# Kernel optimization log

Measured on AMD Instinct MI355X. Metric: run time of the kernel, lower is better.

The kernel has to match this reference:

```python
"""One inference step of a 1-layer hybrid streaming encoder (parallel head groups, Hymba-style).

Per layer: adaLN(c)-modulated RMSNorm -> ONE combined input projection whose columns are split between
  * forgetting-attention heads (FoX): q, k, v (8 heads x 64) and 8 per-head forget-gate logits
  * a short gated convolution group (LFM2 style): gates B, C and input u (512 channels = 8 groups x 64)
Each group's output is RMS-normalised, the two are concatenated and mapped by ONE output projection,
then an adaLN-gated residual add; then an adaLN-modulated squared-ReLU MLP; final adaLN RMSNorm.

Inputs:
  x_prompt (BATCH, SEQ, D_MODEL), x_sample (DEC_BATCH, DEC_SEQ, D_MODEL)
  cache_k, cache_v (DEPTH, DEC_BATCH, PAST_LEN, N_ATT_HEADS, HEAD_DIM)
  cache_logf       (DEPTH, DEC_BATCH, PAST_LEN, N_ATT_HEADS)   per-row log forget values
  cache_conv       (DEPTH, DEC_BATCH, CONV_WIDTH-1, CONV_DIM)  last conv input rows
  c_prompt (BATCH, D_MODEL), c_sample (DEC_BATCH, D_MODEL)      conditioning vectors
  weights (leading DEPTH axis for per-layer arrays)
Returns the tuple:
  (y_prompt (BATCH, SEQ, D_MODEL), y_sample (DEC_BATCH, DEC_SEQ, D_MODEL),
   new_k_prompt (DEPTH, BATCH, SEQ, H, HD), new_v_prompt (DEPTH, BATCH, SEQ, H, HD),
   new_logf_prompt (DEPTH, BATCH, SEQ, H), new_conv_prompt (DEPTH, BATCH, CONV_WIDTH-1, CONV_DIM),
   new_k_sample (DEPTH, DEC_BATCH, DEC_SEQ, H, HD), new_v_sample (DEPTH, DEC_BATCH, DEC_SEQ, H, HD),
   new_logf_sample (DEPTH, DEC_BATCH, DEC_SEQ, H), new_conv_sample (DEPTH, DEC_BATCH, CONV_WIDTH-1, CONV_DIM))
"""
import jax, jax.numpy as jnp
from jax import lax

D_MODEL = 1024
BATCH = 16
SEQ = 4096
DEPTH = 1
DEC_BATCH = 8
DEC_SEQ = 16
PAST_LEN = 4096

N_ATT_HEADS = 8
HEAD_DIM = 64
ATT_DIM = N_ATT_HEADS * HEAD_DIM
N_CONV_GROUPS = 8
CONV_DIM = N_CONV_GROUPS * HEAD_DIM
CONV_WIDTH = 3
D_FF = 4 * D_MODEL
Q_BLOCK = 128
NORM_EPS = 1e-6
PROJ_DIM = 3 * ATT_DIM + N_ATT_HEADS + 3 * CONV_DIM
ATT_SCALE = HEAD_DIM ** -0.5


def rmsnorm(x, g):
    xf = x.astype(jnp.float32)
    y = xf * lax.rsqrt(jnp.mean(xf * xf, axis=-1, keepdims=True) + NORM_EPS)
    return (y * g.astype(jnp.float32)).astype(x.dtype)


def modulate(h, shift, scale):
    return h * (1 + scale[:, None, :]) + shift[:, None, :]


def to_heads(t):
    return t.reshape(t.shape[:-1] + (N_ATT_HEADS, HEAD_DIM))


def mix_inputs(h, w_in, b_f):
    p = h @ w_in
    cuts = [ATT_DIM, 2 * ATT_DIM, 3 * ATT_DIM, 3 * ATT_DIM + N_ATT_HEADS,
            3 * ATT_DIM + N_ATT_HEADS + CONV_DIM, 3 * ATT_DIM + N_ATT_HEADS + 2 * CONV_DIM]
    q, k, v, fl, bg, cg, u = jnp.split(p, cuts, axis=-1)
    logf = jax.nn.log_sigmoid(fl.astype(jnp.float32) + b_f.astype(jnp.float32))
    return to_heads(q), to_heads(k), to_heads(v), logf, bg, cg * u


def fox_prompt(q, k, v, logf):
    B, S = q.shape[0], q.shape[1]
    nb = S // Q_BLOCK
    F = jnp.cumsum(logf, axis=1)
    Fk = F.transpose(0, 2, 1)[:, :, None, :]
    qb = q.reshape(B, nb, Q_BLOCK, N_ATT_HEADS, HEAD_DIM).transpose(1, 0, 2, 3, 4)
    Fqb = F.reshape(B, nb, Q_BLOCK, N_ATT_HEADS).transpose(1, 0, 3, 2)
    kpos = jnp.arange(S)

    def block(args):
        qi, fqi, bi = args
        s = jnp.einsum('bqhd,bkhd->bhqk', qi, k, preferred_element_type=jnp.float32) * ATT_SCALE
        s = s + fqi[..., None] - Fk
        qpos = bi * Q_BLOCK + jnp.arange(Q_BLOCK)
        s = jnp.where(kpos[None, :] <= qpos[:, None], s, -jnp.inf)
        p = jax.nn.softmax(s, axis=-1)
        return jnp.einsum('bhqk,bkhd->bqhd', p.astype(v.dtype), v)

    o = lax.map(block, (qb, Fqb, jnp.arange(nb)))
    return o.transpose(1, 0, 2, 3, 4).reshape(B, S, ATT_DIM)


def fox_sample(q, k, v, logf, ck, cv, clogf):
    B, T = q.shape[0], q.shape[1]
    P = ck.shape[1]
    k_all = jnp.concatenate([ck.astype(k.dtype), k], axis=1)
    v_all = jnp.concatenate([cv.astype(v.dtype), v], axis=1)
    F = jnp.cumsum(jnp.concatenate([clogf.astype(jnp.float32), logf], axis=1), axis=1)
    Fq = F[:, P:].transpose(0, 2, 1)[..., None]
    Fk = F.transpose(0, 2, 1)[:, :, None, :]
    s = jnp.einsum('bqhd,bkhd->bhqk', q, k_all, preferred_element_type=jnp.float32) * ATT_SCALE
    s = s + Fq - Fk
    mask = jnp.arange(P + T)[None, :] <= (P + jnp.arange(T))[:, None]
    s = jnp.where(mask, s, -jnp.inf)
    p = jax.nn.softmax(s, axis=-1)
    o = jnp.einsum('bhqk,bkhd->bqhd', p.astype(v_all.dtype), v_all)
    return o.reshape(B, T, ATT_DIM)


def short_conv(u, prev, w_conv):
    ue = jnp.concatenate([prev.astype(u.dtype), u], axis=1)
    y = lax.conv_general_dilated(ue, w_conv[:, None, :].astype(u.dtype), window_strides=(1,),
                                 padding='VALID', dimension_numbers=('NWC', 'WIO', 'NWC'),
                                 feature_group_count=CONV_DIM)
    return y, ue[:, -(CONV_WIDTH - 1):]


def run_layer(x, c, w_ada, b_ada, g1, g2, w_in, b_f, w_conv, g_att, g_conv, w_out, w_up, w_down,
              attend, conv_prev):
    sh1, sc1, gt1, sh2, sc2, gt2 = jnp.split(jax.nn.silu(c) @ w_ada + b_ada, 6, axis=-1)
    h = modulate(rmsnorm(x, g1), sh1, sc1)
    q, k, v, logf, bg, u = mix_inputs(h, w_in, b_f)
    att = attend(q, k, v, logf)
    cv, conv_state = short_conv(u, conv_prev, w_conv)
    merged = jnp.concatenate([rmsnorm(att, g_att), rmsnorm(bg * cv, g_conv)], axis=-1)
    x = x + gt1[:, None, :] * (merged @ w_out)
    h = modulate(rmsnorm(x, g2), sh2, sc2)
    x = x + gt2[:, None, :] * (jnp.square(jax.nn.relu(h @ w_up)) @ w_down)
    return x, k, v, logf, conv_state


def setup_inputs(seed: int = 0) -> dict:
    key = jax.random.key(seed)
    ks = jax.random.split(key, 24)

    def nrm(k, shape, scale=1.0):
        return jax.random.normal(k, shape, jnp.float32) * scale

    return {
        'x_prompt': nrm(ks[0], (BATCH, SEQ, D_MODEL)),
        'x_sample': nrm(ks[1], (DEC_BATCH, DEC_SEQ, D_MODEL)),
        'cache_k': nrm(ks[2], (DEPTH, DEC_BATCH, PAST_LEN, N_ATT_HEADS, HEAD_DIM)),
        'cache_v': nrm(ks[3], (DEPTH, DEC_BATCH, PAST_LEN, N_ATT_HEADS, HEAD_DIM)),
        'cache_logf': jax.nn.log_sigmoid(3.0 + nrm(ks[4], (DEPTH, DEC_BATCH, PAST_LEN, N_ATT_HEADS))),
        'cache_conv': nrm(ks[5], (DEPTH, DEC_BATCH, CONV_WIDTH - 1, CONV_DIM), 0.5),
        'c_prompt': nrm(ks[6], (BATCH, D_MODEL)),
        'c_sample': nrm(ks[7], (DEC_BATCH, D_MODEL)),
        'w_ada': nrm(ks[8], (DEPTH, D_MODEL, 6 * D_MODEL), 0.2 * D_MODEL ** -0.5),
        'b_ada': nrm(ks[9], (DEPTH, 6 * D_MODEL), 0.01),
        'g_norm1': 1.0 + nrm(ks[10], (DEPTH, D_MODEL), 0.05),
        'g_norm2': 1.0 + nrm(ks[11], (DEPTH, D_MODEL), 0.05),
        'w_in': nrm(ks[12], (DEPTH, D_MODEL, PROJ_DIM), D_MODEL ** -0.5),
        'b_f': 3.0 + nrm(ks[13], (DEPTH, N_ATT_HEADS), 0.5),
        'w_conv': nrm(ks[14], (DEPTH, CONV_WIDTH, CONV_DIM), CONV_WIDTH ** -0.5),
        'g_attn_out': 1.0 + nrm(ks[15], (DEPTH, ATT_DIM), 0.05),
        'g_conv_out': 1.0 + nrm(ks[16], (DEPTH, CONV_DIM), 0.05),
        'w_out': nrm(ks[17], (DEPTH, D_MODEL, D_MODEL), D_MODEL ** -0.5),
        'w_up': nrm(ks[18], (DEPTH, D_MODEL, D_FF), D_MODEL ** -0.5),
        'w_down': nrm(ks[19], (DEPTH, D_FF, D_MODEL), D_FF ** -0.5),
        'w_ada_final': nrm(ks[20], (D_MODEL, 2 * D_MODEL), 0.2 * D_MODEL ** -0.5),
        'b_ada_final': nrm(ks[21], (2 * D_MODEL,), 0.01),
        'g_final': 1.0 + nrm(ks[22], (D_MODEL,), 0.05),
    }


def reference(x_prompt, x_sample, cache_k, cache_v, cache_logf, cache_conv, c_prompt, c_sample,
              w_ada, b_ada, g_norm1, g_norm2, w_in, b_f, w_conv, g_attn_out, g_conv_out, w_out,
              w_up, w_down, w_ada_final, b_ada_final, g_final):
    xp, xs = x_prompt, x_sample
    kp, vp, lp, cp = [], [], [], []
    ksl, vsl, lsl, csl = [], [], [], []
    for l in range(DEPTH):
        lw = (w_ada[l], b_ada[l], g_norm1[l], g_norm2[l], w_in[l], b_f[l], w_conv[l],
              g_attn_out[l], g_conv_out[l], w_out[l], w_up[l], w_down[l])
        prev0 = jnp.zeros((xp.shape[0], CONV_WIDTH - 1, CONV_DIM), xp.dtype)
        xp, k1, v1, f1, s1 = run_layer(xp, c_prompt, *lw, fox_prompt, prev0)
        ck, cv, cf = cache_k[l], cache_v[l], cache_logf[l]
        attend_s = lambda q, k, v, f, ck=ck, cv=cv, cf=cf: fox_sample(q, k, v, f, ck, cv, cf)
        xs, k2, v2, f2, s2 = run_layer(xs, c_sample, *lw, attend_s, cache_conv[l])
        kp.append(k1); vp.append(v1); lp.append(f1); cp.append(s1)
        ksl.append(k2); vsl.append(v2); lsl.append(f2); csl.append(s2)

    def final(x, c):
        sh, sc = jnp.split(jax.nn.silu(c) @ w_ada_final + b_ada_final, 2, axis=-1)
        return modulate(rmsnorm(x, g_final), sh, sc)

    y_prompt = final(xp, c_prompt)
    y_sample = final(xs, c_sample)
    return (y_prompt, y_sample,
            jnp.stack(kp), jnp.stack(vp), jnp.stack(lp), jnp.stack(cp),
            jnp.stack(ksl), jnp.stack(vsl), jnp.stack(lsl), jnp.stack(csl))
```

## Files before the change

kernel.hip:

```cpp
#include <hip/hip_runtime.h>
#include <hip/hip_cooperative_groups.h>
#include <cstdio>
#include <cstdint>
#include <cmath>
namespace cg = cooperative_groups;

constexpr int MP = 65536;
constexpr int MS = 128;
constexpr int MPAD = 65792;
constexpr int DMODEL = 1024, FFD = 4096, NIN = 3072, PROJ = 3080;
constexpr float NORM_EPS = 1e-6f;
constexpr float LOG2E = 1.4426950408889634f;
constexpr float QSCALE = 0.125f * 1.4426950408889634f;
constexpr size_t O_YP = 0, O_YS = 67108864, O_KP = 67239936, O_VP = 100794368, O_LP = 134348800, O_CP = 134873088,
                 O_KS = 134889472, O_VS = 134955008, O_LS = 135020544, O_CS = 135021568;
constexpr size_t MiB = 1u << 20;
constexpr size_t WS_WIN = 0, WS_WOUT = 6 * MiB, WS_WUP = 8 * MiB, WS_WDN = 16 * MiB;
constexpr size_t WS_MOD = 24 * MiB, WS_MODF = 24 * MiB + 640 * 1024, WS_GM2 = 24 * MiB + 896 * 1024, WS_BU = 25 * MiB;
constexpr size_t WS_SST = 25 * MiB + 512 * 1024;
constexpr size_t WS_FS = 26 * MiB, WS_FSS = 28 * MiB, WS_PART = 30 * MiB, WS_SS = 32 * MiB;
constexpr size_t WS_R1 = 40 * MiB;
constexpr size_t R1_XN = WS_R1, R1_Q = WS_R1 + (size_t)MPAD * 2048;
constexpr size_t BUF512 = (size_t)MPAD * 512;
constexpr size_t WS_X1 = WS_R1 + 514 * MiB;
// ... 23 lines not shown
        const long L = (long)i * G + c; if (L >= nwg) return false;
        int wgid = (int)L; { const int q = nwg / NXCD, r = nwg % NXCD, xcd = wgid % NXCD, off = wgid / NXCD; wgid = (xcd < r ? xcd * (q + 1) : r * (q + 1) + (xcd - r) * q) + off; }
        const int nig = WGM * nN, gid = wgid / nig, fm = gid * WGM, gsz = (nM - fm) < WGM ? (nM - fm) : WGM;
        u.pm = fm + ((wgid % nig) % gsz); u.pn = (wgid % nig) / gsz; return true;
    }
    __device__ __forceinline__ void a_ready(const Unit&) const {}
    __device__ __forceinline__ void done(const Unit&) const {}
};

__device__ __forceinline__ unsigned cvt_pk_bf16(float lo, float hi) { unsigned r; asm volatile("v_cvt_pk_bf16_f32 %0, %1, %2" : "=v"(r) : "v"(lo), "v"(hi)); return r; }
typedef float f32x2 __attribute__((ext_vector_type(2)));
__device__ __forceinline__ u32x4 pack8(const f32x4 v0, const f32x4 v1) { u32x4 w; w.x = cvt_pk_bf16(v0[0], v0[1]); w.y = cvt_pk_bf16(v0[2], v0[3]); w.z = cvt_pk_bf16(v1[0], v1[1]); w.w = cvt_pk_bf16(v1[2], v1[3]); return w; }
__device__ __forceinline__ float sumsq4(const f32x4 v) { return (v[0] * v[0] + v[1] * v[1]) + (v[2] * v[2] + v[3] * v[3]); }

struct EpiIn {
    static constexpr bool PERM = true, AFTER_DRAIN = false;
    bf16_t* QB; float* out;
    __device__ __forceinline__ void operator()(const f32x4 (&acc)[2][2][4][2], const Unit& u, int wr, int wc, int fr, int fq) const {
        const int t = u.pn >> 1;
        bf16_t* base = QB + (size_t)t * BUF512;
        const int col0 = (u.pn & 1) * 256 + wc * 32 + 8 * fq;
        const float sc = (t == 0) ? QSCALE : 1.f;
        const bool kv = (t == 1 || t == 2);
        float* fp = out + (t == 1 ? O_KP : O_VP); float* fs = out + (t == 1 ? O_KS : O_VS);
        const int row0 = u.pm * BM + wr * 64 + fr;
#pragma unroll
        for (int ai = 0; ai < 2; ++ai)
#pragma unroll
            for (int m = 0; m < 4; ++m) {
                const int row = row0 + ai * HALF + m * 16;
                bf16_t* rowp = base + (size_t)row * 512 + col0;
                float* fo = nullptr;
                if (kv) { if (row < MP) fo = fp + (size_t)row * 512 + col0; else if (row < MP + MS) fo = fs + (size_t)(row - MP) * 512 + col0; }
#pragma unroll
                for (int bj = 0; bj < 2; ++bj) {
                    const f32x4 v0 = acc[ai][bj][m][0] * sc, v1 = acc[ai][bj][m][1] * sc;
                    *(u32x4*)(rowp + bj * HALF) = pack8(v0, v1);
                    if (fo) { *(f32x4*)(fo + bj * HALF) = v0; *(f32x4*)(fo + bj * HALF + 4) = v1; }
                }
            }
    }
};
struct EpiOut {
    static constexpr bool PERM = true, AFTER_DRAIN = false;
    const float* xp; const float* xs; const float* mod; const float* gm2; float* X1; bf16_t* A2; float* SS;
    __device__ __forceinline__ void operator()(const f32x4 (&acc)[2][2][4][2], const Unit& u, int wr, int wc, int fr, int fq) const {
        const int col0 = u.pn * BM + wc * 32 + 8 * fq;
        const int row0 = u.pm * BM + wr * 64 + fr;
#pragma unroll
        for (int ai = 0; ai < 2; ++ai) {
            if (u.pm == 256 && ai == 1) continue;
#pragma unroll
            for (int m = 0; m < 4; ++m) {
                const int row = row0 + ai * HALF + m * 16;
                const int mr = (u.pm < 256) ? (u.pm >> 4) : 16 + 4 * wr + m;
                const float* xr = (row < MP) ? xp + (size_t)row * 1024 : xs + (size_t)(row - MP) * 1024;
                const float* gt = mod + (size_t)mr * 6144 + 2048; const float* gm = gm2 + (size_t)mr * 1024;
                float s = 0.f;
#pragma unroll
                for (int bj = 0; bj < 2; ++bj) {
                    const int c = col0 + bj * HALF;
                    const f32x4 xa = *(const f32x4*)(xr + c), xb = *(const f32x4*)(xr + c + 4);
                    const f32x4 ga = *(const f32x4*)(gt + c), gb = *(const f32x4*)(gt + c + 4);
                    const f32x4 ma = *(const f32x4*)(gm + c), mb = *(const f32x4*)(gm + c + 4);
                    const f32x4 r0 = xa + ga * acc[ai][bj][m][0], r1 = xb + gb * acc[ai][bj][m][1];
                    *(f32x4*)(X1 + (size_t)row * 1024 + c) = r0; *(f32x4*)(X1 + (size_t)row * 1024 + c + 4) = r1;
                    s += sumsq4(r0) + sumsq4(r1);
                    *(u32x4*)(A2 + (size_t)row * 1024 + c) = pack8(r0 * ma, r1 * mb);
                }
                s += __shfl_xor(s, 16); s += __shfl_xor(s, 32);
                if (fq == 0) SS[(size_t)row * 16 + u.pn * 4 + wc] = s;
            }
        }
    }
};
struct EpiUp {
    static constexpr bool PERM = true, AFTER_DRAIN = false;
    const float* SS; const float* BU; bf16_t* H;
    __device__ __forceinline__ void operator()(const f32x4 (&acc)[2][2][4][2], const Unit& u, int wr, int wc, int fr, int fq) const {
        const int col0 = u.pn * BM + wc * 32 + 8 * fq;
        const int row0 = u.pm * BM + wr * 64 + fr;
#pragma unroll
        for (int ai = 0; ai < 2; ++ai)
#pragma unroll
            for (int m = 0; m < 4; ++m) {
                const int row = row0 + ai * HALF + m * 16;
                const int mr = (u.pm < 256) ? (u.pm >> 4) : (ai == 0 ? 16 + 4 * wr + m : 16);
                const f32x4* sp = (const f32x4*)(SS + (size_t)row * 16);
                const f32x4 s4 = (sp[0] + sp[1]) + (sp[2] + sp[3]);
                const float rstd = 1.0f / sqrtf(((s4[0] + s4[1]) + (s4[2] + s4[3])) * (1.0f / 1024.0f) + NORM_EPS);
                const float* bu = BU + (size_t)mr * 4096;
#pragma unroll
                for (int bj = 0; bj < 2; ++bj) {
                    const int c = col0 + bj * HALF;
                    const f32x4 b0 = *(const f32x4*)(bu + c), b1 = *(const f32x4*)(bu + c + 4);
                    f32x4 v0 = acc[ai][bj][m][0] * rstd + b0, v1 = acc[ai][bj][m][1] * rstd + b1;
#pragma unroll
                    for (int j = 0; j < 4; ++j) { const float a = fmaxf(v0[j], 0.f), b = fmaxf(v1[j], 0.f); v0[j] = a * a; v1[j] = b * b; }
                    *(u32x4*)(H + (size_t)row * 4096 + c) = pack8(v0, v1);
                }
            }
    }
};
struct EpiDown {
    static constexpr bool PERM = true, AFTER_DRAIN = false;
    const float* mod; float* X1;
    __device__ __forceinline__ void operator()(const f32x4 (&acc)[2][2][4][2], const Unit& u, int wr, int wc, int fr, int fq) const {
        const int col0 = u.pn * BM + wc * 32 + 8 * fq;
        const int row0 = u.pm * BM + wr * 64 + fr;
#pragma unroll
        for (int ai = 0; ai < 2; ++ai) {
            if (u.pm == 256 && ai == 1) continue;
#pragma unroll
            for (int m = 0; m < 4; ++m) {
                const int row = row0 + ai * HALF + m * 16;
                const int mr = (u.pm < 256) ? (u.pm >> 4) : 16 + 4 * wr + m;
                const float* gt = mod + (size_t)mr * 6144 + 5120;
                float* xr = X1 + (size_t)row * 1024;
#pragma unroll
                for (int bj = 0; bj < 2; ++bj) {
                    const int c = col0 + bj * HALF;
                    const f32x4 xa = *(const f32x4*)(xr + c), xb = *(const f32x4*)(xr + c + 4);
                    const f32x4 ga = *(const f32x4*)(gt + c), gb = *(const f32x4*)(gt + c + 4);
                    *(f32x4*)(xr + c) = xa + ga * acc[ai][bj][m][0]; *(f32x4*)(xr + c + 4) = xb + gb * acc[ai][bj][m][1];
                }
            }
        }
    }
};

template <class Epi, class Sched, bool ALIGN_EPI = false, bool SP2 = false>
__device__ __forceinline__ void gemm_phase(PG8_LAS unsigned char* lds, const Gemm g, const Sched& S, const Epi& E) {
    int tid_ = threadIdx.x; asm volatile("" : "+v"(tid_));
    const int tid = tid_, wid = __builtin_amdgcn_readfirstlane(tid >> 6), lane = tid & 63, wr = wid >> 2, wc = wid & 3, fr = lane & 15, fq = lane >> 4;
    const int K = g.K, nt = K / BK;
    unsigned voffA[2], voffB[2];
#pragma unroll
    for (int i = 0; i < 2; ++i) { int R, C; stage_rc(tid * 16 + i * 8192, R, C); const int Rb = Epi::PERM ? ((R & ~31) + perm32(R & 31)) : R;
        voffA[i] = (unsigned)(R * K + C) * 2u; voffB[i] = (unsigned)(Rb * K + C) * 2u; }
    const size_t kstep = (size_t)(BK * 2);
    const size_t hstep = (size_t)HALF * K * 2;
    const size_t tstep = 2 * hstep;
    const unsigned ldsw = (unsigned)wid * 1024u;
    const int aoff = lds_byte(wr * 64 + fr, fq * 8), boff = lds_byte(wc * 32 + fr, fq * 8);
#define PG8_SA(b, h) (((b) * 2 + (h)) * HTB)
#define PG8_SB(b, h) ((4 + (b) * 2 + (h)) * HTB)
#define PG8_STAGE(bufoff, gbase, voff) do { _Pragma("unroll") for (int _i = 0; _i < 2; ++_i) \
        __builtin_amdgcn_global_load_lds((const unsigned*)((const char*)(gbase) + (voff)[_i]), (PG8_LAS unsigned*)(lds + (bufoff) + ldsw + _i * 8192), 16, 0, 0); } while (0)
#define PG8_LDA(dst, b, h) do { _Pragma("unroll") for (int m = 0; m < 4; ++m) _Pragma("unroll") for (int k = 0; k < 2; ++k) dst[m][k] = *(const PG8_LAS bf16x8*)(lds + PG8_SA(b, h) + aoff + m * 2048 + k * 1024); } while (0)
#define PG8_LDB(dst, b, h) do { _Pragma("unroll") for (int n = 0; n < 2; ++n) _Pragma("unroll") for (int k = 0; k < 2; ++k) dst[n][k] = *(const PG8_LAS bf16x8*)(lds + PG8_SB(b, h) + boff + n * 2048 + k * 1024); } while (0)
// ... 189 lines not shown
__device__ __forceinline__ void glds16(const void* gsrc, unsigned lds_dst) { unsigned keep;
    asm volatile("s_mov_b32 %0, m0\n\ts_mov_b32 m0, %2\n\ts_nop 0\n\tglobal_load_lds_dwordx4 %1, off\n\ts_mov_b32 m0, %0" : "=&s"(keep) : "v"(gsrc), "s"(lds_dst) : "memory"); }
__device__ __forceinline__ float max3f(float a, float b, float c) { return fmaxf(fmaxf(a, b), c); }
__device__ __forceinline__ float rowmax(const f32x16& p0, const f32x16& p1) {
    float a = max3f(p0[0], p0[1], p1[0]), b = max3f(p0[2], p0[3], p1[1]); a = max3f(a, p1[2], p1[3]);
#pragma unroll
    for (int r = 4; r < 16; r += 4) { a = max3f(a, p0[r], p0[r + 1]); b = max3f(b, p0[r + 2], p0[r + 3]); a = max3f(a, p1[r], p1[r + 1]); b = max3f(b, p1[r + 2], p1[r + 3]); }
    const float m = fmaxf(a, b);
    auto rr = __builtin_amdgcn_permlane32_swap(__float_as_uint(m), __float_as_uint(m), false, false);
    return fmaxf(__uint_as_float(rr[0]), __uint_as_float(rr[1]));
}
#define ATT_WAIT_BAR0() asm volatile("s_waitcnt vmcnt(0) lgkmcnt(0)\n\ts_barrier" ::: "memory")
__device__ __forceinline__ void qkt(f32x16& p0, f32x16& p1, const LAS char* Kslot, const bf16x8* qr, const f32x16& cin, int r32, int hi) {
    const LAS char* kb = Kslot + hi * 1024 + r32 * 16;
#pragma unroll
    for (int d0 = 0; d0 < 4; ++d0) {
        const bf16x8 b0 = *(const LAS bf16x8*)(kb + d0 * 2048);
        const bf16x8 b1 = *(const LAS bf16x8*)(kb + d0 * 2048 + 512);
        if (d0 == 0) { p0 = __builtin_amdgcn_mfma_f32_32x32x16_bf16(b0, qr[0], cin, 0, 0, 0); p1 = __builtin_amdgcn_mfma_f32_32x32x16_bf16(b1, qr[0], cin, 0, 0, 0); }
        else { p0 = __builtin_amdgcn_mfma_f32_32x32x16_bf16(b0, qr[d0], p0, 0, 0, 0); p1 = __builtin_amdgcn_mfma_f32_32x32x16_bf16(b1, qr[d0], p1, 0, 0, 0); }
    }
}
__device__ __forceinline__ void pv(f32x16* o, int vb, bf16x8 pa0, bf16x8 pa1, bf16x8 pa2, bf16x8 pa3) {
#pragma unroll
    for (int d0 = 0; d0 < 2; ++d0) { s16x4 lo[4], hi[4];
#pragma unroll
        for (int ks = 0; ks < 4; ++ks) {
            asm volatile("ds_read_b64_tr_b16 %0,%1 offset:%c2" : "=&v"(lo[ks]) : "v"(vb), "i"(d0 * 4096 + ks * 1024) : "memory");
            asm volatile("ds_read_b64_tr_b16 %0,%1 offset:%c2" : "=&v"(hi[ks]) : "v"(vb), "i"(d0 * 4096 + ks * 1024 + 512) : "memory"); }
        asm volatile("s_waitcnt lgkmcnt(0)" ::: "memory"); __builtin_amdgcn_sched_barrier(0);
#define ATT_PK(k) (bf16x8){lo[k][0], lo[k][1], lo[k][2], lo[k][3], hi[k][0], hi[k][1], hi[k][2], hi[k][3]}
        o[d0] = __builtin_amdgcn_mfma_f32_32x32x16_bf16(pa0, ATT_PK(0), o[d0], 0, 0, 0);
        o[d0] = __builtin_amdgcn_mfma_f32_32x32x16_bf16(pa1, ATT_PK(1), o[d0], 0, 0, 0);
        o[d0] = __builtin_amdgcn_mfma_f32_32x32x16_bf16(pa2, ATT_PK(2), o[d0], 0, 0, 0);
        o[d0] = __builtin_amdgcn_mfma_f32_32x32x16_bf16(pa3, ATT_PK(3), o[d0], 0, 0, 0);
#undef ATT_PK
    }
}
__device__ __forceinline__ void attn_unit(int b, int h, int qb, const bf16* Q, const bf16* __restrict__ K, const bf16* __restrict__ V, bf16* O, const float* __restrict__ F2g, LAS char* shm) {
    int tid_ = threadIdx.x; asm volatile("" : "+v"(tid_));
    const int tid = tid_, lane = tid & 63, r32 = lane & 31, hi = lane >> 5; const int wid = __builtin_amdgcn_readfirstlane(tid >> 6);
    const long rowbase = (long)b * SEQ; const int q0 = qb * QB;
    const bf16* Qw = Q + (rowbase + q0 + wid * QBLK) * DM + h * D;
    const bf16* Kh = K + rowbase * DM + h * D, *Vh = V + rowbase * DM + h * D;
    const unsigned lds0 = (unsigned)(uintptr_t)shm;
    LAS float* wsf = (LAS float*)(shm + LDS_WS) + wid * 64;
    LAS float* Fl = (LAS float*)(shm + LDS_F);
    const bf16* ksrc = Kh + (long)lane * DM + wid * 8;
    const bf16* vsrc = Vh + (long)(16 * (wid & 3) + (lane >> 2)) * DM + (wid >> 2) * 32 + (lane & 3) * 8;
    const unsigned kdst = lds0 + LDS_K + wid * 1024, vdst = lds0 + LDS_V + wid * 1024;
#define DMA_K(t, slot) glds16(ksrc + (long)(t) * KVBLK * DM, (unsigned)__builtin_amdgcn_readfirstlane(kdst + (slot)))
#define DMA_V(t, slot) glds16(vsrc + (long)(t) * KVBLK * DM, (unsigned)__builtin_amdgcn_readfirstlane(vdst + (slot)))
    const int vb0 = (int)(lds0 + LDS_V) + ((lane >> 4) & 1) * 32 + (lane & 3) * 8 + (4 * hi + ((lane & 15) >> 2)) * 64;
    const int NT = (q0 + QB) / KVBLK;
    DMA_K(0, 0); DMA_V(0, 0);
    for (int i = tid; i < NT * 64; i += NTHR) Fl[i] = F2g[i];
    bf16x8 qr[4];
#pragma unroll
    for (int d0 = 0; d0 < 4; ++d0) qr[d0] = *reinterpret_cast<const bf16x8*>(&Qw[(long)r32 * DM + d0 * 16 + hi * 8]);
    const float fqv = F2g[q0 + wid * QBLK + r32];
// ... 85 lines not shown
        else { key0 = 4096; nvalid = 16; const size_t off = ((size_t)(b * 16) * 8 + h) * 64; kbase = a.out + O_KS + off; vbase = a.out + O_VS + off; }
        const bool valid = lane < nvalid; const int key = key0 + lane;
        const float* kp = kbase + (size_t)(valid ? lane : 0) * 512;
        float s[16];
#pragma unroll
        for (int i = 0; i < 16; ++i) s[i] = 0.f;
#pragma unroll 4
        for (int d4 = 0; d4 < 16; ++d4) {
            const f32x4 kk = *(const f32x4*)(kp + 4 * d4);
#pragma unroll
            for (int i = 0; i < 16; ++i) { const f32x4 q4 = *(const LAS f32x4*)(qs + i * 64 + 4 * d4); s[i] += (q4[0] * kk[0] + q4[1] * kk[1]) + (q4[2] * kk[2] + q4[3] * kk[3]); }
        }
        const float fk = F[valid ? key : 0];
#pragma unroll
        for (int i = 0; i < 16; ++i) {
            float sv = s[i] + (F[4096 + i] - fk);
            if (!valid || key > 4096 + i) sv = -INFINITY;
            const float cm = wave_max(sv), mn = fmaxf(m[i], cm), al = __builtin_amdgcn_exp2f(m[i] - mn), p = __builtin_amdgcn_exp2f(sv - mn);
            ll[i] = ll[i] * al + p; o[i] *= al; m[i] = mn; s[i] = p;
        }
#pragma unroll
        for (int i4 = 0; i4 < 4; ++i4) *(LAS f32x4*)(ps + lane * 16 + 4 * i4) = (f32x4){s[4 * i4], s[4 * i4 + 1], s[4 * i4 + 2], s[4 * i4 + 3]};
        LDS_WAIT();
#pragma unroll 4
        for (int k = 0; k < nvalid; ++k) {
            const float v = vbase[(size_t)k * 512 + lane];
#pragma unroll
            for (int i4 = 0; i4 < 4; ++i4) { const f32x4 p4 = *(const LAS f32x4*)(ps + k * 16 + 4 * i4);
                o[4 * i4] += p4[0] * v; o[4 * i4 + 1] += p4[1] * v; o[4 * i4 + 2] += p4[2] * v; o[4 * i4 + 3] += p4[3] * v; }
        }
        LDS_WAIT();
    }
#pragma unroll
    for (int i = 0; i < 16; ++i) ll[i] = wave_sum(ll[i]);
#pragma unroll
    for (int i = 0; i < 16; ++i) red[(wid * 16 + i) * 66 + lane] = o[i];
    if (lane == 0) {
#pragma unroll
        for (int i = 0; i < 16; ++i) { red[(wid * 16 + i) * 66 + 64] = m[i]; red[(wid * 16 + i) * 66 + 65] = ll[i]; }
    }
    __syncthreads();
    {
        const int i = tid >> 5, dd = tid & 31;
        float M = -1e30f;
#pragma unroll
        for (int w = 0; w < 8; ++w) M = fmaxf(M, red[(w * 16 + i) * 66 + 64]);
        float L = 0.f, O0 = 0.f, O1 = 0.f;
// ... 23 lines not shown
#pragma unroll
    for (int i = 0; i < 8; ++i) dst[tid * 8 + i] = (off + v[i]) * LOG2E;
    if (smp && tid == NTHR - 1) {
        float r2 = off + v[7];
        for (int i = 0; i < 16; ++i) { r2 += a.out[O_LS + (size_t)(b * 16 + i) * 8 + h]; dst[4096 + i] = r2 * LOG2E; }
    }
    __syncthreads();
}

__device__ __forceinline__ f32x4 thin_gemm(const bf16* A, int lda, const bf16* Bt, int ldb, int kbeg, int klen, int n0, int wave, int lane) {
    const int fr = lane & 15, fq = lane >> 4;
    const bf16* ap = A + (size_t)(16 * wave + fr) * lda + kbeg + 8 * fq;
    const bf16* bp = Bt + (size_t)(n0 + fr) * ldb + kbeg + 8 * fq;
    f32x4 acc0 = {0.f, 0.f, 0.f, 0.f}, acc1 = {0.f, 0.f, 0.f, 0.f};
#pragma unroll 4
    for (int k = 0; k < klen; k += 64) {
        const bf16x8 a0 = *(const bf16x8*)(ap + k), b0 = *(const bf16x8*)(bp + k), a1 = *(const bf16x8*)(ap + k + 32), b1 = *(const bf16x8*)(bp + k + 32);
        acc0 = __builtin_amdgcn_mfma_f32_16x16x32_bf16(b0, a0, acc0, 0, 0, 0);
        acc1 = __builtin_amdgcn_mfma_f32_16x16x32_bf16(b1, a1, acc1, 0, 0, 0);
    }
    return acc0 + acc1;
}

__global__ void __launch_bounds__(NTHR, 2) hymba_fwd(Args a) {
    extern __shared__ __attribute__((aligned(16))) unsigned char lds_raw[];
    LAS unsigned char* lds = (LAS unsigned char*)lds_raw;
    cg::grid_group grid = cg::this_grid();
    const int tid = threadIdx.x, lane = tid & 63; const int wave = __builtin_amdgcn_readfirstlane(tid >> 6);
    const int G = gridDim.x, bx = blockIdx.x;
    const int vcu = (G % 8 == 0) ? (bx % 8) * (G / 8) + bx / 8 : bx;
    const int gw = vcu * NWAVES + wave, NGW = G * NWAVES;
    unsigned char* ws = a.ws;
    float* mod = (float*)(ws + WS_MOD); float* modf = (float*)(ws + WS_MODF); float* gm2 = (float*)(ws + WS_GM2); float* BU = (float*)(ws + WS_BU);
    bf16* Win_t = (bf16*)(ws + WS_WIN); bf16* Wout_t = (bf16*)(ws + WS_WOUT); bf16* Wup_t = (bf16*)(ws + WS_WUP); bf16* Wdn_t = (bf16*)(ws + WS_WDN);
    bf16* XN = (bf16*)(ws + R1_XN); bf16* QB = (bf16*)(ws + R1_Q); bf16* Hb = (bf16*)(ws + WS_R1);
    float* SST = (float*)(ws + WS_SST);
    float* X1 = (float*)(ws + WS_X1); bf16* A2 = (bf16*)(ws + WS_A2); float* SS = (float*)(ws + WS_SS);

    {
        LAS float* A = (LAS float*)lds; LAS float* red = (LAS float*)(lds + 98304);
        for (int i = tid; i < 24 * 1024; i += NTHR) { const int r = i >> 10, k = i & 1023; const float c = (r < 16) ? a.in[I_CP][r * 1024 + k] : a.in[I_CS][(r - 16) * 1024 + k]; A[i] = c / (1.f + __expf(-c)); }
        __syncthreads();
        for (int grp = bx; grp < 256; grp += G) {
            const int col = grp * 32;
            if (col < 6144) gemv24_group(A, red, a.in[I_WADA], 6144, col, a.in[I_BADA], mod, 6144, tid);
            else gemv24_group(A, red, a.in[I_WADAF], 2048, col - 6144, a.in[I_BADAF], modf, 2048, tid);
// ... 49 lines not shown
            for (int hh = 0; hh < 8; ++hh) { const float t = wave_sum(fl[hh]); z = (lane == hh) ? t : z; }
            if (lane < 8) {
                z += a.in[I_BF][lane];
                const float lf = fminf(z, 0.f) - log1pf(__expf(-fabsf(z)));
                if (row < MP) a.out[O_LP + (size_t)row * 8 + lane] = lf; else a.out[O_LS + (size_t)(row - MP) * 8 + lane] = lf;
            }
        }
    }
    grid.sync();
    {
        for (int seq = bx; seq < 192; seq += G) scan_seq(seq, a, (LAS float*)lds);
        __syncthreads();
        for (int slab = vcu; slab < NIN / 16; slab += G) {
            const int n0 = slab * 16, fr = lane & 15, fq = lane >> 4;
            const f32x4 acc = thin_gemm(XN + (size_t)MP * 1024, 1024, Win_t, 1024, 0, 1024, n0, wave, lane);
            const int c = n0 + 4 * fq, t = c >> 9, cc = c & 511, row = 16 * wave + fr;
            const f32x4 v = acc * ((t == 0) ? QSCALE : 1.f);
            *(u32x2*)(QB + (size_t)t * BUF512 + (size_t)(MP + row) * 512 + cc) = (u32x2){pk2(v[0], v[1]), pk2(v[2], v[3])};
            if (t == 1) *(f32x4*)(a.out + O_KS + (size_t)row * 512 + cc) = v;
            if (t == 2) *(f32x4*)(a.out + O_VS + (size_t)row * 512 + cc) = v;
        }
        pg8::Gemm g{XN, Win_t, MP, NIN, 1024}; pg8::StaticOrder S; S.init(MP, NIN, G, bx);
        pg8::EpiIn E{QB, a.out};
        pg8::gemm_phase<pg8::EpiIn, pg8::StaticOrder, true, true>(lds, g, S, E);
    }
    grid.sync();
    {
        const bf16* Qp = QB; const bf16* Kp = QB + BUF512; const bf16* Vp = QB + 2 * BUF512;
        for (int u = vcu; u < 256; u += G) attn_sample_unit(u >> 5, (u >> 2) & 7, u & 3, a, (LAS char*)lds);
#ifndef NO_ATT
        for (int u = vcu; u < 2048; u += G) {
            const int c = u & 255, i = u >> 8; const int bh = c >> 1, par = c & 1;
            const int k = 7 - i;
            const int qb = par ? ((k & 1) ? 4 * (k >> 1) + 2 : 4 * (k >> 1) + 1) : ((k & 1) ? 4 * (k >> 1) + 3 : 4 * (k >> 1));
            att::attn_unit(bh >> 3, bh & 7, qb, Qp, Kp, Vp, (bf16*)Qp, (const float*)(ws + WS_FS) + (size_t)bh * 4096, (LAS char*)lds);
        }
#endif
    }
    grid.sync();
    {
        {
            LAS float* A = (LAS float*)lds; LAS float* red = (LAS float*)(lds + 98304);
            if (bx < 128) {
                for (int i = tid; i < 24 * 1024; i += NTHR) { const int r = i >> 10, k = i & 1023; A[i] = mod[(size_t)r * 6144 + 3072 + k]; }
                __syncthreads();
                for (int grp = bx; grp < 128; grp += G) gemv24_group(A, red, a.in[I_WUP], 4096, grp * 32, nullptr, BU, 4096, tid);
            }
        }
        const bf16* Ob = QB; const bf16* BGb = QB + 3 * BUF512; const bf16* CGb = QB + 4 * BUF512; const bf16* Ub = QB + 5 * BUF512;
        bf16* MG = XN;
        const int c0 = 8 * lane;
        float gatt[8], gconv[8], w0[8], w1[8], w2[8];
#pragma unroll
        for (int j = 0; j < 8; ++j) { gatt[j] = a.in[I_GATT][c0 + j]; gconv[j] = a.in[I_GCONV][c0 + j]; w0[j] = a.in[I_WCONV][c0 + j]; w1[j] = a.in[I_WCONV][512 + c0 + j]; w2[j] = a.in[I_WCONV][1024 + c0 + j]; }
        for (int run = gw; run < 2048 + 8; run += NGW) {
            const bool smp = run >= 2048; const int bs = run - 2048;
            const int row0 = smp ? MP + bs * 16 : run * 32; const int nrows = smp ? 16 : 32;
            float um2[8], um1[8];
            if (smp) {
#pragma unroll
                for (int j = 0; j < 8; ++j) { um2[j] = a.in[I_CCONV][(size_t)(bs * 2) * 512 + c0 + j]; um1[j] = a.in[I_CCONV][(size_t)(bs * 2 + 1) * 512 + c0 + j]; }
            } else if ((row0 & 4095) == 0) {
#pragma unroll
                for (int j = 0; j < 8; ++j) { um2[j] = 0.f; um1[j] = 0.f; }
            } else {
                float ca[8], ua[8];
                unpack8(*(const u32x4*)(CGb + (size_t)(row0 - 2) * 512 + c0), ca); unpack8(*(const u32x4*)(Ub + (size_t)(row0 - 2) * 512 + c0), ua);
#pragma unroll
                for (int j = 0; j < 8; ++j) um2[j] = ca[j] * ua[j];
                unpack8(*(const u32x4*)(CGb + (size_t)(row0 - 1) * 512 + c0), ca); unpack8(*(const u32x4*)(Ub + (size_t)(row0 - 1) * 512 + c0), ua);
#pragma unroll
                for (int j = 0; j < 8; ++j) um1[j] = ca[j] * ua[j];
// ... 42 lines not shown
#pragma unroll
                        for (int j = 0; j < 8; ++j) co[j] = u8[j]; }
#pragma unroll
                for (int j = 0; j < 8; ++j) { um2[j] = um1[j]; um1[j] = u8[j]; }
            }
        }
    }
    grid.sync();
    {
        for (int slab = vcu; slab < 64; slab += G) {
            const int n0 = slab * 16, fr = lane & 15, fq = lane >> 4;
            const f32x4 acc = thin_gemm(XN + (size_t)MP * 1024, 1024, Wout_t, 1024, 0, 1024, n0, wave, lane);
            const int c = n0 + 4 * fq, row = 16 * wave + fr, mr = 16 + wave;
            const f32x4 xv = *(const f32x4*)(a.in[I_XS] + (size_t)row * 1024 + c), gt = *(const f32x4*)(mod + (size_t)mr * 6144 + 2048 + c), gm = *(const f32x4*)(gm2 + (size_t)mr * 1024 + c);
            const f32x4 r0 = xv + gt * acc;
            *(f32x4*)(X1 + (size_t)(MP + row) * 1024 + c) = r0;
            const f32x4 am = r0 * gm;
            *(u32x2*)(A2 + (size_t)(MP + row) * 1024 + c) = (u32x2){pk2(am[0], am[1]), pk2(am[2], am[3])};
            float s = (r0[0] * r0[0] + r0[1] * r0[1]) + (r0[2] * r0[2] + r0[3] * r0[3]);
            s += __shfl_xor(s, 16); s += __shfl_xor(s, 32);
            if (fq == 0) SST[row * 64 + slab] = s;
        }
        pg8::Gemm g{XN, Wout_t, MP, 1024, 1024}; pg8::StaticOrder S; S.init(MP, 1024, G, bx);
        pg8::EpiOut E{a.in[I_XP], a.in[I_XS], mod, gm2, X1, A2, SS};
        pg8::gemm_phase<pg8::EpiOut, pg8::StaticOrder, true, true>(lds, g, S, E);
    }
    grid.sync();
    {
        for (int slab = vcu; slab < 256; slab += G) {
            const int n0 = slab * 16, fr = lane & 15, fq = lane >> 4;
            const int row = 16 * wave + fr, mr = 16 + wave;
            const f32x4* sp = (const f32x4*)(SST + row * 64 + 16 * fq);
            const f32x4 s4 = (sp[0] + sp[1]) + (sp[2] + sp[3]);
            float s = (s4[0] + s4[1]) + (s4[2] + s4[3]);
            s += __shfl_xor(s, 16); s += __shfl_xor(s, 32);
            const float rstd = 1.0f / sqrtf(s * (1.0f / 1024.0f) + NORM_EPS);
            const f32x4 acc = thin_gemm(A2 + (size_t)MP * 1024, 1024, Wup_t, 1024, 0, 1024, n0, wave, lane);
            const int c = n0 + 4 * fq;
            f32x4 v = acc * rstd + *(const f32x4*)(BU + (size_t)mr * 4096 + c);
#pragma unroll
            for (int j = 0; j < 4; ++j) { const float q = fmaxf(v[j], 0.f); v[j] = q * q; }
            *(u32x2*)(Hb + (size_t)(MP + row) * 4096 + c) = (u32x2){pk2(v[0], v[1]), pk2(v[2], v[3])};
        }
        pg8::Gemm g{A2, Wup_t, MP, FFD, 1024}; pg8::StaticOrder S; S.init(MP, FFD, G, bx);
        pg8::EpiUp E{SS, BU, Hb};
        pg8::gemm_phase<pg8::EpiUp, pg8::StaticOrder, true, true>(lds, g, S, E);
    }
    grid.sync();
    {
        for (int slab = vcu; slab < 256; slab += G) {
            const int n0 = (slab & 63) * 16, ks = slab >> 6, fr = lane & 15, fq = lane >> 4;
            const f32x4 acc = thin_gemm(Hb + (size_t)MP * 4096, 4096, Wdn_t, 4096, ks * 1024, 1024, n0, wave, lane);
            const int c = n0 + 4 * fq, row = 16 * wave + fr, mr = 16 + wave;
            const f32x4 gt = *(const f32x4*)(mod + (size_t)mr * 6144 + 5120 + c);
            float* xo = X1 + (size_t)(MP + row) * 1024 + c;
#pragma unroll
            for (int j = 0; j < 4; ++j) atomicAdd(xo + j, gt[j] * acc[j]);
        }
        pg8::Gemm g{Hb, Wdn_t, MP, 1024, FFD}; pg8::StaticOrder S; S.init(MP, 1024, G, bx);
        pg8::EpiDown E{mod, X1};
        pg8::gemm_phase<pg8::EpiDown, pg8::StaticOrder, true, true>(lds, g, S, E);
    }
    grid.sync();
    {
        f32x4 gfv[4];
#pragma unroll
        for (int j = 0; j < 4; ++j) gfv[j] = ((const f32x4*)a.in[I_GF])[lane + 64 * j];
        for (int row = gw; row < MP + MS; row += NGW) {
            const int mr = (row < MP) ? (row >> 12) : 16 + ((row - MP) >> 4);
// ... 35 lines not shown
```

Before: 2.977 ms.

## Specialize GEMM epilogues to prompt rows, hoist per-tile loads, reorder attention PV MFMAs

The GEMM epilogues now assume every tile covers only prompt rows, so the per-row sample-branch logic and modulation loads are hoisted out of the row loops. The up-projection epilogue computes each tile's row rstd once into an LDS table, behind a barrier. Attention output is redirected to the A2 buffer instead of aliasing the Q buffer. The PV routine issues all transposed LDS reads before interleaving MFMAs across the two output halves, and a sample-attention loop is unrolled further. REP_GEMM/REP_ATT repeat macros are added for profiling but default to 1.

```diff
diff --git a/kernel.hip b/kernel.hip
--- a/kernel.hip
+++ b/kernel.hip
@@ -69,7 +69,7 @@
         const int col0 = (u.pn & 1) * 256 + wc * 32 + 8 * fq;
         const float sc = (t == 0) ? QSCALE : 1.f;
         const bool kv = (t == 1 || t == 2);
-        float* fp = out + (t == 1 ? O_KP : O_VP); float* fs = out + (t == 1 ? O_KS : O_VS);
+        float* fp = out + (t == 1 ? O_KP : O_VP);
         const int row0 = u.pm * BM + wr * 64 + fr;
 #pragma unroll
         for (int ai = 0; ai < 2; ++ai)
@@ -78,7 +78,7 @@
                 const int row = row0 + ai * HALF + m * 16;
                 bf16_t* rowp = base + (size_t)row * 512 + col0;
                 float* fo = nullptr;
-                if (kv) { if (row < MP) fo = fp + (size_t)row * 512 + col0; else if (row < MP + MS) fo = fs + (size_t)(row - MP) * 512 + col0; }
+                if (kv) fo = fp + (size_t)row * 512 + col0;
 #pragma unroll
                 for (int bj = 0; bj < 2; ++bj) {
                     const f32x4 v0 = acc[ai][bj][m][0] * sc, v1 = acc[ai][bj][m][1] * sc;
@@ -90,58 +90,62 @@
 };
 struct EpiOut {
     static constexpr bool PERM = true, AFTER_DRAIN = false;
-    const float* xp; const float* xs; const float* mod; const float* gm2; float* X1; bf16_t* A2; float* SS;
+    const float* xp; const float* mod; const float* gm2; float* X1; bf16_t* A2; float* SS;
     __device__ __forceinline__ void operator()(const f32x4 (&acc)[2][2][4][2], const Unit& u, int wr, int wc, int fr, int fq) const {
         const int col0 = u.pn * BM + wc * 32 + 8 * fq;
         const int row0 = u.pm * BM + wr * 64 + fr;
-#pragma unroll
-        for (int ai = 0; ai < 2; ++ai) {
-            if (u.pm == 256 && ai == 1) continue;
+        const int mr = u.pm >> 4;
+        const float* gt = mod + (size_t)mr * 6144 + 2048 + col0; const float* gm = gm2 + (size_t)mr * 1024 + col0;
+        f32x4 gtv[2][2], gmv[2][2];
+#pragma unroll
+        for (int bj = 0; bj < 2; ++bj) { gtv[bj][0] = *(const f32x4*)(gt + bj * HALF); gtv[bj][1] = *(const f32x4*)(gt + bj * HALF + 4); gmv[bj][0] = *(const f32x4*)(gm + bj * HALF); gmv[bj][1] = *(const f32x4*)(gm + bj * HALF + 4); }
+#pragma unroll
+        for (int ai = 0; ai < 2; ++ai)
 #pragma unroll
             for (int m = 0; m < 4; ++m) {
                 const int row = row0 + ai * HALF + m * 16;
-                const int mr = (u.pm < 256) ? (u.pm >> 4) : 16 + 4 * wr + m;
-                const float* xr = (row < MP) ? xp + (size_t)row * 1024 : xs + (size_t)(row - MP) * 1024;
-                const float* gt = mod + (size_t)mr * 6144 + 2048; const float* gm = gm2 + (size_t)mr * 1024;
+                const float* xr = xp + (size_t)row * 1024 + col0;
+                f32x4 xv[2][2];
+#pragma unroll
+                for (int bj = 0; bj < 2; ++bj) { xv[bj][0] = *(const f32x4*)(xr + bj * HALF); xv[bj][1] = *(const f32x4*)(xr + bj * HALF + 4); }
                 float s = 0.f;
 #pragma unroll
                 for (int bj = 0; bj < 2; ++bj) {
                     const int c = col0 + bj * HALF;
-                    const f32x4 xa = *(const f32x4*)(xr + c), xb = *(const f32x4*)(xr + c + 4);
-                    const f32x4 ga = *(const f32x4*)(gt + c), gb = *(const f32x4*)(gt + c + 4);
-                    const f32x4 ma = *(const f32x4*)(gm + c), mb = *(const f32x4*)(gm + c + 4);
-                    const f32x4 r0 = xa + ga * acc[ai][bj][m][0], r1 = xb + gb * acc[ai][bj][m][1];
+                    const f32x4 r0 = xv[bj][0] + gtv[bj][0] * acc[ai][bj][m][0], r1 = xv[bj][1] + gtv[bj][1] * acc[ai][bj][m][1];
                     *(f32x4*)(X1 + (size_t)row * 1024 + c) = r0; *(f32x4*)(X1 + (size_t)row * 1024 + c + 4) = r1;
                     s += sumsq4(r0) + sumsq4(r1);
-                    *(u32x4*)(A2 + (size_t)row * 1024 + c) = pack8(r0 * ma, r1 * mb);
+                    *(u32x4*)(A2 + (size_t)row * 1024 + c) = pack8(r0 * gmv[bj][0], r1 * gmv[bj][1]);
                 }
                 s += __shfl_xor(s, 16); s += __shfl_xor(s, 32);
                 if (fq == 0) SS[(size_t)row * 16 + u.pn * 4 + wc] = s;
             }
-        }
     }
 };
 struct EpiUp {
     static constexpr bool PERM = true, AFTER_DRAIN = false;
-    const float* SS; const float* BU; bf16_t* H;
+    const float* SS; const float* BU; bf16_t* H; PG8_LAS float* rtab;
     __device__ __forceinline__ void operator()(const f32x4 (&acc)[2][2][4][2], const Unit& u, int wr, int wc, int fr, int fq) const {
         const int col0 = u.pn * BM + wc * 32 + 8 * fq;
         const int row0 = u.pm * BM + wr * 64 + fr;
+        { const int t = (wr * 4 + wc) * 64 + fq * 16 + fr;
+          if (t < 256) { const f32x4* sp = (const f32x4*)(SS + (size_t)(u.pm * BM + t) * 16); const f32x4 s4 = (sp[0] + sp[1]) + (sp[2] + sp[3]);
+              rtab[t] = 1.0f / sqrtf(((s4[0] + s4[1]) + (s4[2] + s4[3])) * (1.0f / 1024.0f) + NORM_EPS); } }
+        const float* bu = BU + (size_t)(u.pm >> 4) * 4096 + col0;
+        f32x4 bv[2][2];
+#pragma unroll
+        for (int bj = 0; bj < 2; ++bj) { bv[bj][0] = *(const f32x4*)(bu + bj * HALF); bv[bj][1] = *(const f32x4*)(bu + bj * HALF + 4); }
+        asm volatile("s_waitcnt lgkmcnt(0)" ::: "memory"); __builtin_amdgcn_s_barrier(); asm volatile("" ::: "memory");
 #pragma unroll
         for (int ai = 0; ai < 2; ++ai)
 #pragma unroll
             for (int m = 0; m < 4; ++m) {
                 const int row = row0 + ai * HALF + m * 16;
-                const int mr = (u.pm < 256) ? (u.pm >> 4) : (ai == 0 ? 16 + 4 * wr + m : 16);
-                const f32x4* sp = (const f32x4*)(SS + (size_t)row * 16);
-                const f32x4 s4 = (sp[0] + sp[1]) + (sp[2] + sp[3]);
-                const float rstd = 1.0f / sqrtf(((s4[0] + s4[1]) + (s4[2] + s4[3])) * (1.0f / 1024.0f) + NORM_EPS);
-                const float* bu = BU + (size_t)mr * 4096;
+                const float rstd = rtab[ai * HALF + wr * 64 + m * 16 + fr];
 #pragma unroll
                 for (int bj = 0; bj < 2; ++bj) {
                     const int c = col0 + bj * HALF;
-                    const f32x4 b0 = *(const f32x4*)(bu + c), b1 = *(const f32x4*)(bu + c + 4);
-                    f32x4 v0 = acc[ai][bj][m][0] * rstd + b0, v1 = acc[ai][bj][m][1] * rstd + b1;
+                    f32x4 v0 = acc[ai][bj][m][0] * rstd + bv[bj][0], v1 = acc[ai][bj][m][1] * rstd + bv[bj][1];
 #pragma unroll
                     for (int j = 0; j < 4; ++j) { const float a = fmaxf(v0[j], 0.f), b = fmaxf(v1[j], 0.f); v0[j] = a * a; v1[j] = b * b; }
                     *(u32x4*)(H + (size_t)row * 4096 + c) = pack8(v0, v1);
@@ -155,24 +159,21 @@
     __device__ __forceinline__ void operator()(const f32x4 (&acc)[2][2][4][2], const Unit& u, int wr, int wc, int fr, int fq) const {
         const int col0 = u.pn * BM + wc * 32 + 8 * fq;
         const int row0 = u.pm * BM + wr * 64 + fr;
-#pragma unroll
-        for (int ai = 0; ai < 2; ++ai) {
-            if (u.pm == 256 && ai == 1) continue;
+        const float* gt = mod + (size_t)(u.pm >> 4) * 6144 + 5120 + col0;
+        f32x4 gtv[2][2];
+#pragma unroll
+        for (int bj = 0; bj < 2; ++bj) { gtv[bj][0] = *(const f32x4*)(gt + bj * HALF); gtv[bj][1] = *(const f32x4*)(gt + bj * HALF + 4); }
+#pragma unroll
+        for (int ai = 0; ai < 2; ++ai)
 #pragma unroll
             for (int m = 0; m < 4; ++m) {
-                const int row = row0 + ai * HALF + m * 16;
-                const int mr = (u.pm < 256) ? (u.pm >> 4) : 16 + 4 * wr + m;
-                const float* gt = mod + (size_t)mr * 6144 + 5120;
-                float* xr = X1 + (size_t)row * 1024;
-#pragma unroll
-                for (int bj = 0; bj < 2; ++bj) {
-                    const int c = col0 + bj * HALF;
-                    const f32x4 xa = *(const f32x4*)(xr + c), xb = *(const f32x4*)(xr + c + 4);
-                    const f32x4 ga = *(const f32x4*)(gt + c), gb = *(const f32x4*)(gt + c + 4);
-                    *(f32x4*)(xr + c) = xa + ga * acc[ai][bj][m][0]; *(f32x4*)(xr + c + 4) = xb + gb * acc[ai][bj][m][1];
-                }
-            }
-        }
+                float* xr = X1 + (size_t)(row0 + ai * HALF + m * 16) * 1024 + col0;
+                f32x4 xv[2][2];
+#pragma unroll
+                for (int bj = 0; bj < 2; ++bj) { xv[bj][0] = *(const f32x4*)(xr + bj * HALF); xv[bj][1] = *(const f32x4*)(xr + bj * HALF + 4); }
+#pragma unroll
+                for (int bj = 0; bj < 2; ++bj) { *(f32x4*)(xr + bj * HALF) = xv[bj][0] + gtv[bj][0] * acc[ai][bj][m][0]; *(f32x4*)(xr + bj * HALF + 4) = xv[bj][1] + gtv[bj][1] * acc[ai][bj][m][1]; }
+            }
     }
 };
 
@@ -408,20 +409,24 @@
     }
 }
 __device__ __forceinline__ void pv(f32x16* o, int vb, bf16x8 pa0, bf16x8 pa1, bf16x8 pa2, bf16x8 pa3) {
-#pragma unroll
-    for (int d0 = 0; d0 < 2; ++d0) { s16x4 lo[4], hi[4];
+    s16x4 lo[2][4], hi[2][4];
+#pragma unroll
+    for (int d0 = 0; d0 < 2; ++d0)
 #pragma unroll
         for (int ks = 0; ks < 4; ++ks) {
-            asm volatile("ds_read_b64_tr_b16 %0,%1 offset:%c2" : "=&v"(lo[ks]) : "v"(vb), "i"(d0 * 4096 + ks * 1024) : "memory");
-            asm volatile("ds_read_b64_tr_b16 %0,%1 offset:%c2" : "=&v"(hi[ks]) : "v"(vb), "i"(d0 * 4096 + ks * 1024 + 512) : "memory"); }
-        asm volatile("s_waitcnt lgkmcnt(0)" ::: "memory"); __builtin_amdgcn_sched_barrier(0);
-#define ATT_PK(k) (bf16x8){lo[k][0], lo[k][1], lo[k][2], lo[k][3], hi[k][0], hi[k][1], hi[k][2], hi[k][3]}
-        o[d0] = __builtin_amdgcn_mfma_f32_32x32x16_bf16(pa0, ATT_PK(0), o[d0], 0, 0, 0);
-        o[d0] = __builtin_amdgcn_mfma_f32_32x32x16_bf16(pa1, ATT_PK(1), o[d0], 0, 0, 0);
-        o[d0] = __builtin_amdgcn_mfma_f32_32x32x16_bf16(pa2, ATT_PK(2), o[d0], 0, 0, 0);
-        o[d0] = __builtin_amdgcn_mfma_f32_32x32x16_bf16(pa3, ATT_PK(3), o[d0], 0, 0, 0);
+            asm volatile("ds_read_b64_tr_b16 %0,%1 offset:%c2" : "=&v"(lo[d0][ks]) : "v"(vb), "i"(d0 * 4096 + ks * 1024) : "memory");
+            asm volatile("ds_read_b64_tr_b16 %0,%1 offset:%c2" : "=&v"(hi[d0][ks]) : "v"(vb), "i"(d0 * 4096 + ks * 1024 + 512) : "memory"); }
+    asm volatile("s_waitcnt lgkmcnt(0)" ::: "memory"); __builtin_amdgcn_sched_barrier(0);
+#define ATT_PK(d, k) (bf16x8){lo[d][k][0], lo[d][k][1], lo[d][k][2], lo[d][k][3], hi[d][k][0], hi[d][k][1], hi[d][k][2], hi[d][k][3]}
+    o[0] = __builtin_amdgcn_mfma_f32_32x32x16_bf16(pa0, ATT_PK(0, 0), o[0], 0, 0, 0);
+    o[1] = __builtin_amdgcn_mfma_f32_32x32x16_bf16(pa0, ATT_PK(1, 0), o[1], 0, 0, 0);
+    o[0] = __builtin_amdgcn_mfma_f32_32x32x16_bf16(pa1, ATT_PK(0, 1), o[0], 0, 0, 0);
+    o[1] = __builtin_amdgcn_mfma_f32_32x32x16_bf16(pa1, ATT_PK(1, 1), o[1], 0, 0, 0);
+    o[0] = __builtin_amdgcn_mfma_f32_32x32x16_bf16(pa2, ATT_PK(0, 2), o[0], 0, 0, 0);
+    o[1] = __builtin_amdgcn_mfma_f32_32x32x16_bf16(pa2, ATT_PK(1, 2), o[1], 0, 0, 0);
+    o[0] = __builtin_amdgcn_mfma_f32_32x32x16_bf16(pa3, ATT_PK(0, 3), o[0], 0, 0, 0);
+    o[1] = __builtin_amdgcn_mfma_f32_32x32x16_bf16(pa3, ATT_PK(1, 3), o[1], 0, 0, 0);
 #undef ATT_PK
-    }
 }
 __device__ __forceinline__ void attn_unit(int b, int h, int qb, const bf16* Q, const bf16* __restrict__ K, const bf16* __restrict__ V, bf16* O, const float* __restrict__ F2g, LAS char* shm) {
     int tid_ = threadIdx.x; asm volatile("" : "+v"(tid_));
@@ -553,7 +558,7 @@
 #pragma unroll
         for (int i4 = 0; i4 < 4; ++i4) *(LAS f32x4*)(ps + lane * 16 + 4 * i4) = (f32x4){s[4 * i4], s[4 * i4 + 1], s[4 * i4 + 2], s[4 * i4 + 3]};
         LDS_WAIT();
-#pragma unroll 4
+#pragma unroll 8
         for (int k = 0; k < nvalid; ++k) {
             const float v = vbase[(size_t)k * 512 + lane];
 #pragma unroll
@@ -623,6 +628,9 @@
     return acc0 + acc1;
 }
 
+#ifndef REP_GEMM
+#define REP_GEMM 1
+#endif
 __global__ void __launch_bounds__(NTHR, 2) hymba_fwd(Args a) {
     extern __shared__ __attribute__((aligned(16))) unsigned char lds_raw[];
     LAS unsigned char* lds = (LAS unsigned char*)lds_raw;
@@ -718,20 +726,22 @@
         }
         pg8::Gemm g{XN, Win_t, MP, NIN, 1024}; pg8::StaticOrder S; S.init(MP, NIN, G, bx);
         pg8::EpiIn E{QB, a.out};
-        pg8::gemm_phase<pg8::EpiIn, pg8::StaticOrder, true, true>(lds, g, S, E);
+        for (int rep_ = 0; rep_ < REP_GEMM; ++rep_) pg8::gemm_phase<pg8::EpiIn, pg8::StaticOrder, true, true>(lds, g, S, E);
     }
     grid.sync();
     {
         const bf16* Qp = QB; const bf16* Kp = QB + BUF512; const bf16* Vp = QB + 2 * BUF512;
         for (int u = vcu; u < 256; u += G) attn_sample_unit(u >> 5, (u >> 2) & 7, u & 3, a, (LAS char*)lds);
-#ifndef NO_ATT
+#ifndef REP_ATT
+#define REP_ATT 1
+#endif
+        for (int rep_ = 0; rep_ < REP_ATT; ++rep_)
         for (int u = vcu; u < 2048; u += G) {
             const int c = u & 255, i = u >> 8; const int bh = c >> 1, par = c & 1;
             const int k = 7 - i;
             const int qb = par ? ((k & 1) ? 4 * (k >> 1) + 2 : 4 * (k >> 1) + 1) : ((k & 1) ? 4 * (k >> 1) + 3 : 4 * (k >> 1));
-            att::attn_unit(bh >> 3, bh & 7, qb, Qp, Kp, Vp, (bf16*)Qp, (const float*)(ws + WS_FS) + (size_t)bh * 4096, (LAS char*)lds);
-        }
-#endif
+            att::attn_unit(bh >> 3, bh & 7, qb, Qp, Kp, Vp, A2, (const float*)(ws + WS_FS) + (size_t)bh * 4096, (LAS char*)lds);
+        }
     }
     grid.sync();
     {
@@ -743,7 +753,7 @@
                 for (int grp = bx; grp < 128; grp += G) gemv24_group(A, red, a.in[I_WUP], 4096, grp * 32, nullptr, BU, 4096, tid);
             }
         }
-        const bf16* Ob = QB; const bf16* BGb = QB + 3 * BUF512; const bf16* CGb = QB + 4 * BUF512; const bf16* Ub = QB + 5 * BUF512;
+        const bf16* Ob = A2; const bf16* BGb = QB + 3 * BUF512; const bf16* CGb = QB + 4 * BUF512; const bf16* Ub = QB + 5 * BUF512;
         bf16* MG = XN;
         const int c0 = 8 * lane;
         float gatt[8], gconv[8], w0[8], w1[8], w2[8];
@@ -832,8 +842,8 @@
             if (fq == 0) SST[row * 64 + slab] = s;
         }
         pg8::Gemm g{XN, Wout_t, MP, 1024, 1024}; pg8::StaticOrder S; S.init(MP, 1024, G, bx);
-        pg8::EpiOut E{a.in[I_XP], a.in[I_XS], mod, gm2, X1, A2, SS};
-        pg8::gemm_phase<pg8::EpiOut, pg8::StaticOrder, true, true>(lds, g, S, E);
+        pg8::EpiOut E{a.in[I_XP], mod, gm2, X1, A2, SS};
+        for (int rep_ = 0; rep_ < REP_GEMM; ++rep_) pg8::gemm_phase<pg8::EpiOut, pg8::StaticOrder, true, true>(lds, g, S, E);
     }
     grid.sync();
     {
@@ -853,8 +863,8 @@
             *(u32x2*)(Hb + (size_t)(MP + row) * 4096 + c) = (u32x2){pk2(v[0], v[1]), pk2(v[2], v[3])};
         }
         pg8::Gemm g{A2, Wup_t, MP, FFD, 1024}; pg8::StaticOrder S; S.init(MP, FFD, G, bx);
-        pg8::EpiUp E{SS, BU, Hb};
-        pg8::gemm_phase<pg8::EpiUp, pg8::StaticOrder, true, true>(lds, g, S, E);
+        pg8::EpiUp E{SS, BU, Hb, (LAS float*)(lds + RING_BYTES)};
+        for (int rep_ = 0; rep_ < REP_GEMM; ++rep_) pg8::gemm_phase<pg8::EpiUp, pg8::StaticOrder, true, true>(lds, g, S, E);
     }
     grid.sync();
     {
```

Result: no change. 2.939 ms (-1.3%).
